# Performance work log

Measured on AMD Instinct MI355X. Metric: run time of the kernel, lower is better.

The kernel has to match this reference:

```python
"""Hybrid parallel-head-group backbone block for a latent diffusion / flow-matching generator.

Each layer: adaLN modulation -> RMSNorm -> one combined input projection whose columns feed three head groups
(multi-head latent attention with 2-D axial rotary key, 2-D neighbourhood attention with relative position bias,
Fourier token mixing) -> concatenation -> one output projection -> gated residual; then adaLN -> RMSNorm -> gated
MLP with centred depthwise convolution -> gated residual. Context tokens are an un-noised prefix processed by the
same weights (modulated by c_ctx), reading only context tokens; latent tokens read latent + context tokens.

Inputs: x (BATCH, SEQ, D_MODEL), c (BATCH, D_MODEL), ctx (BATCH, CTX_LEN, D_MODEL), c_ctx (D_MODEL,),
per-layer weights stacked on a leading DEPTH axis, g_final (D_MODEL,).
Output: latent stream (BATCH, SEQ, D_MODEL).
"""
import jax, jax.numpy as jnp
from jax import lax
import numpy as np

D_MODEL = 2048
BATCH = 4
SEQ = 4096
DEPTH = 2

GRID_W = 64
CTX_LEN = 256
EPS = 1e-6

MLA_HEADS = 8
MLA_NOPE = 128
MLA_ROPE = 64
MLA_V = 128
MLA_Q_RANK = 512
MLA_KV_RANK = 512
MLA_SCALE = (MLA_NOPE + MLA_ROPE) ** -0.5
ROPE_BASE = 10000.0

NA_HEADS = 4
NA_HEAD_DIM = 128
NA_KH = 8
NA_KW = 16
NA_SCALE = NA_HEAD_DIM ** -0.5

FN_GROUPS = 4
FN_CH = 128

MLA_WIDTH = MLA_HEADS * MLA_V
NA_WIDTH = NA_HEADS * NA_HEAD_DIM
FN_WIDTH = FN_GROUPS * FN_CH
MIX_WIDTH = MLA_WIDTH + NA_WIDTH + FN_WIDTH
IN_SPLITS = (MLA_Q_RANK, MLA_KV_RANK, MLA_ROPE, NA_WIDTH, NA_WIDTH, NA_WIDTH, FN_WIDTH)
IN_COLS = sum(IN_SPLITS)

D_FF = 5632
CONV_W = 3
Q_BLOCK = 128


def rmsnorm(x, g):
    xf = x.astype(jnp.float32)
    y = xf * lax.rsqrt(jnp.mean(xf * xf, axis=-1, keepdims=True) + EPS)
    return (y * g.astype(jnp.float32)).astype(x.dtype)


def split_columns(u):
    offs = np.cumsum(IN_SPLITS)[:-1].tolist()
    return jnp.split(u, offs, axis=-1)


def axial_angles(rows, cols):
    n = MLA_ROPE // 4
    freqs = ROPE_BASE ** (-jnp.arange(n, dtype=jnp.float32) / n)
    ang_r = rows.astype(jnp.float32)[:, None, None] * freqs
    ang_c = cols.astype(jnp.float32)[:, None, None] * freqs
    return ang_r, ang_c


def rotate(x, ang):
    n = x.shape[-1] // 2
    x1, x2 = x[..., :n], x[..., n:]
    cos, sin = jnp.cos(ang).astype(x.dtype), jnp.sin(ang).astype(x.dtype)
    return jnp.concatenate([x1 * cos - x2 * sin, x2 * cos + x1 * sin], axis=-1)


def axial_rope(x, ang_r, ang_c):
    h = x.shape[-1] // 2
    return jnp.concatenate([rotate(x[..., :h], ang_r), rotate(x[..., h:], ang_c)], axis=-1)


def mla_qkv(c_q, c_kv, k_r, g_q, w_uq, g_kv, w_ukv, angles):
    B, L, _ = c_q.shape
    q = (rmsnorm(c_q, g_q) @ w_uq).reshape(B, L, MLA_HEADS, MLA_NOPE + MLA_ROPE)
    kv = (rmsnorm(c_kv, g_kv) @ w_ukv).reshape(B, L, MLA_HEADS, MLA_NOPE + MLA_V)
    q_nope, q_rope = q[..., :MLA_NOPE], q[..., MLA_NOPE:]
    k_nope, v = kv[..., :MLA_NOPE], kv[..., MLA_NOPE:]
    k_rope = k_r[:, :, None, :]
    if angles is not None:
        q_rope = axial_rope(q_rope, *angles)
        k_rope = axial_rope(k_rope, *angles)
    q = jnp.concatenate([q_nope, q_rope], axis=-1)
    k = jnp.concatenate([k_nope, jnp.broadcast_to(k_rope, (B, L, MLA_HEADS, MLA_ROPE))], axis=-1)
    return q, k, v


def blocked_attention(q, k, v, scale):
    B, L, H, dq = q.shape
    dv = v.shape[-1]
    nb = L // Q_BLOCK
    qb = q.reshape(B, nb, Q_BLOCK, H, dq).transpose(1, 0, 2, 3, 4)

    def one_block(qi):
        s = jnp.einsum('bqhd,bkhd->bhqk', qi, k, preferred_element_type=jnp.float32) * scale
        p = jax.nn.softmax(s, axis=-1).astype(v.dtype)
        return jnp.einsum('bhqk,bkhd->bqhd', p, v)

    o = lax.map(one_block, qb)
    return o.transpose(1, 0, 2, 3, 4).reshape(B, L, H * dv)


def neighborhood_attention(q, k, v, k_ctx, v_ctx, rpb):
    B, S, H, d = q.shape
    rows = S // GRID_W
    kh = min(NA_KH, rows)
    qg = q.reshape(B, rows, GRID_W, H, d)
    kg = k.reshape(B, rows, GRID_W, H, d)
    vg = v.reshape(B, rows, GRID_W, H, d)
    w_idx = jnp.arange(GRID_W)
    col_start = jnp.clip(w_idx - NA_KW // 2, 0, GRID_W - NA_KW)
    col_idx = col_start[:, None] + jnp.arange(NA_KW)
    rel_col = col_idx - w_idx[:, None] + (NA_KW - 1)
    nwin = kh * NA_KW

    def one_row(r):
        rs = jnp.clip(r - kh // 2, 0, rows - kh)
        q_r = lax.dynamic_index_in_dim(qg, r, axis=1, keepdims=False)
        k_rows = lax.dynamic_slice_in_dim(kg, rs, kh, axis=1)
        v_rows = lax.dynamic_slice_in_dim(vg, rs, kh, axis=1)
        k_win = k_rows[:, :, col_idx]
        v_win = v_rows[:, :, col_idx]
        rel_row = rs + jnp.arange(kh) - r + (NA_KH - 1)
        bias = rpb[:, rel_row[None, :, None], rel_col[:, None, :]]
        s_win = jnp.einsum('bwhd,bawjhd->bhwaj', q_r, k_win, preferred_element_type=jnp.float32) * NA_SCALE
        s_win = s_win + bias.astype(jnp.float32)
        s_ctx = jnp.einsum('bwhd,bchd->bhwc', q_r, k_ctx, preferred_element_type=jnp.float32) * NA_SCALE
        s = jnp.concatenate([s_win.reshape(B, H, GRID_W, nwin), s_ctx], axis=-1)
        p = jax.nn.softmax(s, axis=-1).astype(v.dtype)
        p_win = p[..., :nwin].reshape(B, H, GRID_W, kh, NA_KW)
        p_ctx = p[..., nwin:]
        return (jnp.einsum('bhwaj,bawjhd->bwhd', p_win, v_win)
                + jnp.einsum('bhwc,bchd->bwhd', p_ctx, v_ctx))

    o = lax.map(one_row, jnp.arange(rows))
    return o.transpose(1, 0, 2, 3, 4).reshape(B, S, H * d)


def fourier_mix(f, w_fnet):
    B, L, _ = f.shape
    fg = f.reshape(B, L, FN_GROUPS, FN_CH).astype(jnp.float32)
    spec = jnp.fft.fft2(fg, axes=(1, 3), norm='ortho').real.astype(f.dtype)
    return jnp.einsum('blgc,gcd->blgd', spec, w_fnet).reshape(B, L, FN_WIDTH)


def conv_ffn(h, w_up, conv_w, conv_b, w_down):
    L = h.shape[1]
    u = h @ w_up
    up = jnp.pad(u, ((0, 0), (CONV_W // 2, CONV_W // 2), (0, 0)))
    u = sum(up[:, j:j + L] * conv_w[j] for j in range(CONV_W)) + conv_b
    gate, val = jnp.split(u, 2, axis=-1)
    return (jax.nn.silu(gate) * val) @ w_down


def heads(t, n_heads):
    B, L, _ = t.shape
    return t.reshape(B, L, n_heads, -1)


def setup_inputs(seed: int = 0) -> dict:
    key = jax.random.key(seed)
    ks = jax.random.split(key, 24)
    D = D_MODEL

    def nrm(k, shape, scale):
        return jax.random.normal(k, shape, jnp.float32) * scale

    return {
        'x': nrm(ks[0], (BATCH, SEQ, D), 1.0),
        'c': nrm(ks[1], (BATCH, D), 1.0),
        'ctx': nrm(ks[2], (BATCH, CTX_LEN, D), 1.0),
        'c_ctx': nrm(ks[3], (D,), 1.0),
        'w_mod': nrm(ks[4], (DEPTH, D, 6 * D), D ** -0.5),
        'b_mod': nrm(ks[5], (DEPTH, 6 * D), 0.02),
        'g_attn': 1.0 + nrm(ks[6], (DEPTH, D), 0.02),
        'g_ffn': 1.0 + nrm(ks[7], (DEPTH, D), 0.02),
        'w_in': nrm(ks[8], (DEPTH, D, IN_COLS), D ** -0.5),
        'g_q': 1.0 + nrm(ks[9], (DEPTH, MLA_Q_RANK), 0.02),
        'w_uq': nrm(ks[10], (DEPTH, MLA_Q_RANK, MLA_HEADS * (MLA_NOPE + MLA_ROPE)), MLA_Q_RANK ** -0.5),
        'g_kv': 1.0 + nrm(ks[11], (DEPTH, MLA_KV_RANK), 0.02),
        'w_ukv': nrm(ks[12], (DEPTH, MLA_KV_RANK, MLA_HEADS * (MLA_NOPE + MLA_V)), MLA_KV_RANK ** -0.5),
        'na_rpb': nrm(ks[13], (DEPTH, NA_HEADS, 2 * NA_KH - 1, 2 * NA_KW - 1), 0.1),
        'w_fnet': nrm(ks[14], (DEPTH, FN_GROUPS, FN_CH, FN_CH), FN_CH ** -0.5),
        'w_out': nrm(ks[15], (DEPTH, MIX_WIDTH, D), MIX_WIDTH ** -0.5),
        'w_up': nrm(ks[16], (DEPTH, D, 2 * D_FF), D ** -0.5),
        'conv_w': nrm(ks[17], (DEPTH, CONV_W, 2 * D_FF), CONV_W ** -0.5),
        'conv_b': nrm(ks[18], (DEPTH, 2 * D_FF), 0.02),
        'w_down': nrm(ks[19], (DEPTH, D_FF, D), D_FF ** -0.5),
        'g_final': 1.0 + nrm(ks[20], (D,), 0.02),
    }


def reference(x, c, ctx, c_ctx, w_mod, b_mod, g_attn, g_ffn, w_in, g_q, w_uq, g_kv, w_ukv,
              na_rpb, w_fnet, w_out, w_up, conv_w, conv_b, w_down, g_final):
    S = x.shape[1]
    pos = jnp.arange(S)
    angles = axial_angles(pos // GRID_W, pos % GRID_W)
    xc = ctx
    mod_in = jax.nn.silu(c)
    modc_in = jax.nn.silu(c_ctx)

    for l in range(DEPTH):
        ctx_out = l < DEPTH - 1
        sh1, sc1, gt1, sh2, sc2, gt2 = jnp.split((mod_in @ w_mod[l] + b_mod[l])[:, None, :], 6, axis=-1)
        csh1, csc1, cgt1, csh2, csc2, cgt2 = jnp.split(modc_in @ w_mod[l] + b_mod[l], 6, axis=-1)

        h = rmsnorm(x, g_attn[l]) * (1 + sc1) + sh1
        hc = rmsnorm(xc, g_attn[l]) * (1 + csc1) + csh1
        cq, ckv, kr, qn, kn, vn, f = split_columns(h @ w_in[l])
        cq_c, ckv_c, kr_c, qn_c, kn_c, vn_c, f_c = split_columns(hc @ w_in[l])

        q_m, k_m, v_m = mla_qkv(cq, ckv, kr, g_q[l], w_uq[l], g_kv[l], w_ukv[l], angles)
        q_mc, k_mc, v_mc = mla_qkv(cq_c, ckv_c, kr_c, g_q[l], w_uq[l], g_kv[l], w_ukv[l], None)
        o_mla = blocked_attention(q_m, jnp.concatenate([k_m, k_mc], axis=1),
                                  jnp.concatenate([v_m, v_mc], axis=1), MLA_SCALE)
        kn_c, vn_c = heads(kn_c, NA_HEADS), heads(vn_c, NA_HEADS)
        o_na = neighborhood_attention(heads(qn, NA_HEADS), heads(kn, NA_HEADS), heads(vn, NA_HEADS),
                                      kn_c, vn_c, na_rpb[l])
        o_fn = fourier_mix(f, w_fnet[l])
        x = x + gt1 * (jnp.concatenate([o_mla, o_na, o_fn], axis=-1) @ w_out[l])

        if ctx_out:
            o_mla_c = blocked_attention(q_mc, k_mc, v_mc, MLA_SCALE)
            o_na_c = blocked_attention(heads(qn_c, NA_HEADS), kn_c, vn_c, NA_SCALE)
            o_fn_c = fourier_mix(f_c, w_fnet[l])
            xc = xc + cgt1 * (jnp.concatenate([o_mla_c, o_na_c, o_fn_c], axis=-1) @ w_out[l])

        h2 = rmsnorm(x, g_ffn[l]) * (1 + sc2) + sh2
        x = x + gt2 * conv_ffn(h2, w_up[l], conv_w[l], conv_b[l], w_down[l])
        if ctx_out:
            h2c = rmsnorm(xc, g_ffn[l]) * (1 + csc2) + csh2
            xc = xc + cgt2 * conv_ffn(h2c, w_up[l], conv_w[l], conv_b[l], w_down[l])

    return rmsnorm(x, g_final)
```

## Files before the change

### kernel.hip

```cpp
#include <hip/hip_runtime.h>
#include <hip/hip_cooperative_groups.h>
#include <cstdio>
namespace cg = cooperative_groups;

#define LAS __attribute__((address_space(3)))
#define DI __device__ __forceinline__
typedef unsigned short bf16_t;
typedef short bf16x8 __attribute__((ext_vector_type(8)));
typedef short s16x4 __attribute__((ext_vector_type(4)));
typedef float f32x4 __attribute__((ext_vector_type(4)));
typedef float f32x2 __attribute__((ext_vector_type(2)));
typedef float f32x16 __attribute__((ext_vector_type(16)));
typedef unsigned u32x4 __attribute__((ext_vector_type(4)));
typedef unsigned u32x2 __attribute__((ext_vector_type(2)));
typedef __bf16 bfv2 __attribute__((ext_vector_type(2)));

constexpr int D = 2048, NB = 4, SEQ = 4096, CTXL = 256, ML = NB * SEQ, MC = NB * CTXL, MT = ML + MC;
constexpr int INC = 3136, UC = 3328;
constexpr int U_CQ = 0, U_CKV = 512, U_QN = 1024, U_KN = 1536, U_VN = 2048, U_F = 2560, U_KR = 3072;
constexpr int DFF = 5632, KEYS = SEQ + CTXL;
constexpr float EPS = 1e-6f, LOG2E = 1.4426950408889634f;
constexpr int NT = 512;
constexpr int LDS_BYTES = 136 * 1024;

constexpr size_t al(size_t x) { return (x + 255) & ~(size_t)255; }
constexpr size_t WS_WIN = 0;
constexpr size_t WS_WUQ = WS_WIN + al((size_t)2 * UC * D * 2);
constexpr size_t WS_WUKV = WS_WUQ + al((size_t)2 * 1536 * 512 * 2);
constexpr size_t WS_WOUT = WS_WUKV + al((size_t)2 * 4096 * 512 * 2);
constexpr size_t WS_WUP = WS_WOUT + al((size_t)2 * D * D * 2);
constexpr size_t WS_WDN = WS_WUP + al((size_t)2 * 2 * DFF * D * 2);
constexpr size_t WS_WC = WS_WDN + al((size_t)2 * D * DFF * 2);
constexpr size_t WS_DFTC = WS_WC + al((size_t)2 * 1024 * 512 * 2);
constexpr size_t WS_TRIG = WS_DFTC + al((size_t)256 * 512 * 2);
constexpr size_t WS_ROPE = WS_TRIG + al(4096 * 8);
constexpr size_t WS_MOD = WS_ROPE + al(64 * 16 * 8);
constexpr size_t WS_CTR = WS_MOD + al((size_t)2 * 5 * 12288 * 4);
constexpr size_t WS_X = WS_CTR + 256;
// ... 298 lines not shown
                    f32x4 w[2][4];
#pragma unroll
                    for (int t = 0; t < 3; ++t) w[bj][t] = *(const f32x4*)(cw + (size_t)t * 2 * DFF + bj * DFF + cg_);
                    w[bj][3] = *(const f32x4*)(cb + bj * DFF + cg_);
#pragma unroll
                    for (int m = 0; m < 4; ++m) {
                        const int tok = tok0 + 16 * m + fr; const int msk = tok < ML ? 4095 : 255;
                        const bool hu = (tok & msk) != 0, hd = ((tok + 1) & msk) != 0;
                        f32x4 r = acc[ai][bj][m][n] * w[bj][1] + w[bj][3];
#pragma unroll
                        for (int j = 0; j < 4; ++j) {
                            const float su = (m > 0 && fr == 15) ? acc[ai][bj][(m + 3) & 3][n][j] : acc[ai][bj][m][n][j];
                            const float sd = (m < 3 && fr == 0) ? acc[ai][bj][(m + 1) & 3][n][j] : acc[ai][bj][m][n][j];
                            const float uu = dpp_ror1(su), dd = dpp_ror15(sd);
                            r[j] += hu ? uu * w[bj][0][j] : 0.f; r[j] += hd ? dd * w[bj][2][j] : 0.f; }
                        if (bj == 0) {
#pragma unroll
                            for (int j = 0; j < 4; ++j) o[m][j] = r[j] * __builtin_amdgcn_rcpf(1.f + __builtin_amdgcn_exp2f(-LOG2E * r[j]));
                        } else o[m] = o[m] * r;
                    }
                }
#pragma unroll
                for (int m = 0; m < 4; ++m) { const int li = 16 * m + fr, tok = tok0 + li;
                    if (li >= 1 && li <= 62 && tok < Mq) { u32x2 v; v.x = pk2(o[m][0], o[m][1]); v.y = pk2(o[m][2], o[m][3]);
                        *(u32x2*)(ACT + (size_t)tok * DFF + cg_) = v; } }
            }
        }
    }
};

struct Frame {
    LAS unsigned char* lds; unsigned char* ldsg; int tid, lane, wave, G, vcu;
    const Params& P; unsigned char* ws;
    DI const float* inp(int i) const { return P.in[i]; }
    DI int nrep(int d) const { int n = 1 + d; asm volatile("" : "+s"(n)); return n; }
    DI void refresh() { int t = threadIdx.x; asm volatile("" : "+v"(t)); tid = t; lane = t & 63; wave = __builtin_amdgcn_readfirstlane(t >> 6);
        unsigned char* w = P.ws; asm volatile("" : "+s"(w)); ws = w;
        int g = gridDim.x, bx = blockIdx.x; asm volatile("" : "+s"(g), "+s"(bx)); G = g; vcu = (g % 8 == 0) ? (bx % 8) * (g / 8) + bx / 8 : bx; }
};

DI void p_mod(const Frame& F) {
    float* sv = (float*)F.ldsg; float* red = sv + 5 * 2048;
    const float* c = F.inp(1); const float* cc = F.inp(3);
    for (int i = F.tid; i < 5 * 2048; i += NT) { const int r = i >> 11, k = i & 2047; const float v = r < 4 ? c[r * 2048 + k] : cc[k]; sv[i] = v / (1.f + __expf(-v)); }
    __syncthreads();
    float* mod = (float*)(F.ws + WS_MOD);
    for (int tile = F.vcu; tile < 768; tile += F.G) {
        const int l = tile / 384, colb = (tile % 384) * 32, cl = F.tid & 31, kg = F.tid >> 5;
        const float* w = F.inp(4) + (size_t)l * 2048 * 12288 + colb + cl;
        float a0 = 0.f, a1 = 0.f, a2 = 0.f, a3 = 0.f, a4 = 0.f;
#pragma unroll 16
        for (int k = kg * 128; k < kg * 128 + 128; ++k) { const float wv = __builtin_nontemporal_load(w + (size_t)k * 12288); a0 += sv[k] * wv; a1 += sv[2048 + k] * wv; a2 += sv[4096 + k] * wv; a3 += sv[6144 + k] * wv; a4 += sv[8192 + k] * wv; }
        float* rp = red + (kg * 32 + cl) * 5; rp[0] = a0; rp[1] = a1; rp[2] = a2; rp[3] = a3; rp[4] = a4;
        __syncthreads();
        if (F.tid < 160) { const int r = F.tid >> 5; float s = 0.f;
#pragma unroll
            for (int q = 0; q < 16; ++q) s += red[(q * 32 + cl) * 5 + r];
            mod[(size_t)(l * 5 + r) * 12288 + colb + cl] = s + F.inp(5)[l * 12288 + colb + cl]; }
        __syncthreads();
    }
}
DI void p_tables(const Frame& F) {
    const int gt = F.vcu * NT + F.tid, gn = F.G * NT;
    f32x2* t4096 = (f32x2*)F.ldsg;
    __syncthreads();
    for (int i = F.tid; i < 4096; i += NT) { f32x2 v; v.x = cospif((float)i / 2048.f); v.y = sinpif((float)i / 2048.f); t4096[i] = v; }
    __syncthreads();
    f32x2* rope = (f32x2*)(F.ws + WS_ROPE);
    for (int i = gt; i < 1024; i += gn) { const int pos = i >> 4, k = i & 15; const float fr = powf(10000.f, -(float)k / 16.f); const float a = (float)pos * fr; f32x2 v; v.x = cosf(a); v.y = sinf(a); rope[i] = v; }
    if (gt < 32) ((unsigned*)(F.ws + WS_CTR))[gt] = 0u;
    if (F.tid == 0) *(float**)(F.ws + WS_CTR + 128) = F.P.out;
    bf16_t* dc = (bf16_t*)F.P.out + (size_t)4096 * 8192;
    for (int i = gt; i < 256 * 512; i += gn) { const int lp = i >> 9, cc = i & 511, part = cc >> 8, l = cc & 255; const f32x2 t = t4096[((lp * l) & 255) * 16];
        dc[i] = f2bf((part ? -t.y : t.x) * (1.f / 16.f)); }
    bf16_t* wc = (bf16_t*)(F.ws + WS_WC); const float* wf = F.inp(14);
    for (int i = gt; i < 2 * 4 * 2 * 128 * 128; i += gn) {
        const int d = i & 127, cch = (i >> 7) & 127, part = (i >> 14) & 1, g = (i >> 15) & 3, l = i >> 17;
        const float* wp = wf + ((size_t)(l * 4 + g) * 128) * 128 + d; float sacc = 0.f;
        for (int c2 = 0; c2 < 128; ++c2) { const f32x2 t = t4096[((cch * c2) & 127) * 32]; sacc += (part ? t.y : t.x) * wp[(size_t)c2 * 128]; }
        sacc *= 0.08838834764831845f;
        bf16_t* row = wc + ((size_t)l * 1024 + (g * 2 + part) * 128 + d) * 512;
#pragma unroll
        for (int g2 = 0; g2 < 4; ++g2) row[g2 * 128 + cch] = (g2 == g) ? f2bf(sacc) : (bf16_t)0;
    }
    bf16_t* dft = (bf16_t*)F.P.out;
    for (int ch = gt; ch < 4096 * 1024; ch += gn) { const int lp = ch >> 10, c8 = ch & 1023, part = c8 >> 9, l0 = (c8 & 511) * 8; f32x4 a, b;
#pragma unroll
        for (int j = 0; j < 4; ++j) { const f32x2 t0 = t4096[(lp * (l0 + j)) & 4095], t1 = t4096[(lp * (l0 + 4 + j)) & 4095];
            a[j] = (part ? -t0.y : t0.x) * (1.f / 64.f); b[j] = (part ? -t1.y : t1.x) * (1.f / 64.f); }
        *(u32x4*)(dft + (size_t)lp * 8192 + part * 4096 + l0) = pk8(a, b); }
    __syncthreads();
}
struct CvDesc { const float* src; const float* kscale; bf16_t* dst; int K, Nsrc, Ndst, mapid, ntiles; };
DI int cv_map(int mapid, int n) {
    if (mapid == 1) return n < 1024 ? n : (n < 3072 ? n + 64 : (n < 3136 ? n - 2048 : -1));
    if (mapid == 2) { const int which = n >> 10, h = (n >> 7) & 7, j = n & 127; return h * 256 + which * 128 + j; }
    if (mapid == 3) { const int pn = n >> 8, bj = (n >> 7) & 1, q = n & 127; return bj * DFF + pn * 128 + q; }
    return n;
}
DI CvDesc cv_desc(const Frame& F, int m) {
    const int l = m / 6, j = m % 6; CvDesc d; d.kscale = nullptr; d.mapid = 0;
    if (j == 0) { d.src = F.inp(8) + (size_t)l * D * INC; d.K = D; d.Nsrc = INC; d.dst = (bf16_t*)(F.ws + WS_WIN) + (size_t)l * UC * D; d.Ndst = UC; d.mapid = 1; }
    else if (j == 1) { d.src = F.inp(10) + (size_t)l * 512 * 1536; d.K = 512; d.Nsrc = 1536; d.dst = (bf16_t*)(F.ws + WS_WUQ) + (size_t)l * 1536 * 512; d.Ndst = 1536; d.kscale = F.inp(9) + l * 512; }
    else if (j == 2) { d.src = F.inp(12) + (size_t)l * 512 * 2048; d.K = 512; d.Nsrc = 2048; d.dst = (bf16_t*)(F.ws + WS_WUKV) + (size_t)l * 2048 * 512; d.Ndst = 2048; d.kscale = F.inp(11) + l * 512; d.mapid = 2; }
    else if (j == 3) { d.src = F.inp(15) + (size_t)l * D * D; d.K = D; d.Nsrc = D; d.dst = (bf16_t*)(F.ws + WS_WOUT) + (size_t)l * D * D; d.Ndst = D; }
    else if (j == 4) { d.src = F.inp(16) + (size_t)l * D * 2 * DFF; d.K = D; d.Nsrc = 2 * DFF; d.dst = (bf16_t*)(F.ws + WS_WUP) + (size_t)l * 2 * DFF * D; d.Ndst = 2 * DFF; d.mapid = 3; }
    else { d.src = F.inp(19) + (size_t)l * DFF * D; d.K = DFF; d.Nsrc = D; d.dst = (bf16_t*)(F.ws + WS_WDN) + (size_t)l * D * DFF; d.Ndst = D; }
    d.ntiles = (d.Ndst / 128) * (d.K / 64); return d;
}
struct CvTile { const float* src; const float* kscale; bf16_t* dst; int K, Nsrc, sc0, sc1, n0, k0; bool ok; };
DI CvTile cv_tile(const Frame& F, int t) {
    CvTile r; r.ok = false;
    for (int m = 0; m < 12; ++m) { const CvDesc d = cv_desc(F, m);
        if (t < d.ntiles) { const int ntn = d.Ndst / 128; r.n0 = (t % ntn) * 128; r.k0 = (t / ntn) * 64; r.src = d.src; r.kscale = d.kscale; r.dst = d.dst; r.K = d.K; r.Nsrc = d.Nsrc;
            r.sc0 = cv_map(d.mapid, r.n0); r.sc1 = cv_map(d.mapid, r.n0 + 64); r.ok = true; return r; }
        t -= d.ntiles; }
    return r;
}
DI void cv_load(const Frame& F, const CvTile& t, f32x4 (&r)[4]) {
#pragma unroll
    for (int h = 0; h < 2; ++h) { const int sc = h ? t.sc1 : t.sc0;
#pragma unroll
        for (int p = 0; p < 2; ++p) { const int kk = p * 32 + (F.tid >> 4);
            f32x4 v = {0.f, 0.f, 0.f, 0.f};
            if (sc >= 0) { v = __builtin_nontemporal_load((const f32x4*)(t.src + (size_t)(t.k0 + kk) * t.Nsrc + sc + (F.tid & 15) * 4)); if (t.kscale) v *= t.kscale[t.k0 + kk]; }
            r[h * 2 + p] = v; } }
}
DI void p_convert(const Frame& F) {
    float* ts = (float*)F.ldsg;
    int t = F.vcu; CvTile cur = cv_tile(F, t); f32x4 r[4]; int buf = 0;
    if (cur.ok) cv_load(F, cur, r);
    while (cur.ok) {
        float* tb = ts + buf * (2 * 64 * 65);
#pragma unroll
        for (int h = 0; h < 2; ++h)
#pragma unroll
            for (int p = 0; p < 2; ++p) { const int kk = p * 32 + (F.tid >> 4); float* q = tb + h * (64 * 65) + kk * 65 + (F.tid & 15) * 4;
                q[0] = r[h * 2 + p][0]; q[1] = r[h * 2 + p][1]; q[2] = r[h * 2 + p][2]; q[3] = r[h * 2 + p][3]; }
        __syncthreads();
        const CvTile nxt = cv_tile(F, t + F.G);
        if (nxt.ok) cv_load(F, nxt, r);
#pragma unroll
        for (int h = 0; h < 2; ++h) { const int n = F.tid >> 3, kc = F.tid & 7; const float* q = tb + h * (64 * 65) + n; f32x4 a, b;
#pragma unroll
            for (int j = 0; j < 4; ++j) { a[j] = q[(kc * 8 + j) * 65]; b[j] = q[(kc * 8 + 4 + j) * 65]; }
            *(u32x4*)(cur.dst + (size_t)(cur.n0 + h * 64 + n) * cur.K + cur.k0 + kc * 8) = pk8(a, b); }
        buf ^= 1; t += F.G; cur = nxt;
    }
    __syncthreads();
}

DI void norm_phase(const Frame& F, const float* xl, const float* xc, int M, const float* g, const float* modl, int sh_off, int sc_off, bf16_t* H, float* outf) {
    const int gw = F.vcu * 8 + F.wave, nw = F.G * 8;
    for (int row = gw; row < M; row += nw) {
        const float* xr = row < ML ? xl + (size_t)row * D : xc + (size_t)(row - ML) * D;
        f32x4 v[8]; float ss = 0.f;
#pragma unroll
        for (int i = 0; i < 4; ++i) { v[2 * i] = *(const f32x4*)(xr + i * 512 + F.lane * 8); v[2 * i + 1] = *(const f32x4*)(xr + i * 512 + F.lane * 8 + 4); ss += sq4(v[2 * i]) + sq4(v[2 * i + 1]); }
#pragma unroll
        for (int o = 32; o >= 1; o >>= 1) ss += shx(ss, o, F.lane);
        const float rs = __builtin_amdgcn_rsqf(ss * (1.f / 2048.f) + EPS);
        const int midx = row < ML ? (row >> 12) : 4;
#pragma unroll
        for (int i = 0; i < 4; ++i) { const int col = i * 512 + F.lane * 8;
            const f32x4 g0 = *(const f32x4*)(g + col), g1 = *(const f32x4*)(g + col + 4);
            if (outf) { *(f32x4*)(outf + (size_t)row * D + col) = v[2 * i] * rs * g0; *(f32x4*)(outf + (size_t)row * D + col + 4) = v[2 * i + 1] * rs * g1; }
            else { const float* mp = modl + (size_t)midx * 12288 + col;
                const f32x4 s0 = *(const f32x4*)(mp + sc_off), s1 = *(const f32x4*)(mp + sc_off + 4), h0 = *(const f32x4*)(mp + sh_off), h1 = *(const f32x4*)(mp + sh_off + 4);
                *(u32x4*)(H + (size_t)row * D + col) = pk8(v[2 * i] * rs * g0 * (1.f + s0) + h0, v[2 * i + 1] * rs * g1 * (1.f + s1) + h1); } }
    }
}

struct AttnItem {
    const bf16_t* q; const bf16_t* kn; const bf16_t* kr; const bf16_t* vt; bf16_t* o;
    int ldq, ldk, ldo, lat_row0, ctx_row0, t0, ntl, nctx, mode, r0, hn;
};
template <int DQ>
DI void attn_item(const Frame& F, const AttnItem& it, const float* rpb_lds) {
    constexpr int KP = DQ + 8, VP = 72, KS = DQ / 16;
    constexpr int KBYTES = 64 * KP * 2, VBYTES = 128 * VP * 2, BUF = KBYTES + VBYTES;
    LAS unsigned char* base = F.lds;
    int tid = threadIdx.x; asm volatile("" : "+v"(tid));
    const int lane = tid & 63, w = __builtin_amdgcn_readfirstlane(tid >> 6), qq = lane & 31, hh = lane >> 5;
    const int ntile = it.ntl + it.nctx;
    u32x4 rk[2], rr, rv[2];
    auto gload = [&](int ti) {
        int rowb, vcol;
        if (ti < it.ntl) { const int kt = it.t0 + ti; rowb = it.lat_row0 + kt * 64; vcol = kt * 64; } else { const int j = ti - it.ntl; rowb = it.ctx_row0 + j * 64; vcol = SEQ + j * 64; }
#pragma unroll
        for (int i = 0; i < 2; ++i) { const int id = tid + i * NT; rk[i] = *(const u32x4*)(it.kn + (size_t)(rowb + (id >> 4)) * it.ldk + (id & 15) * 8);
            rv[i] = *(const u32x4*)(it.vt + (size_t)(id >> 3) * KEYS + vcol + (id & 7) * 8); }
        if (DQ == 192) rr = *(const u32x4*)(it.kr + (size_t)(rowb + (tid >> 3)) * UC + (tid & 7) * 8);
    };
    auto lstore = [&](int buf) {
        LAS unsigned char* kb = base + buf * BUF; LAS unsigned char* vb = kb + KBYTES;
#pragma unroll
        for (int i = 0; i < 2; ++i) { const int id = tid + i * NT; *(LAS u32x4*)(kb + ((id >> 4) * KP + (id & 15) * 8) * 2) = rk[i];
            *(LAS u32x4*)(vb + ((id >> 3) * VP + (id & 7) * 8) * 2) = rv[i]; }
        if (DQ == 192) *(LAS u32x4*)(kb + ((tid >> 3) * KP + 128 + (tid & 7) * 8) * 2) = rr;
    };
    bf16x8 qf[KS];
    { const bf16_t* qp = it.q + (size_t)(32 * w + qq) * it.ldq + 8 * hh;
#pragma unroll
        for (int ks = 0; ks < KS; ++ks) qf[ks] = *(const bf16x8*)(qp + 16 * ks); }
    f32x16 o[4];
#pragma unroll
    for (int db = 0; db < 4; ++db)
#pragma unroll
        for (int i = 0; i < 16; ++i) o[db][i] = 0.f;
    float mrun = -INFINITY, lrun = 0.f;
    const int r = it.r0 + (w >> 1), wq = 32 * (w & 1) + qq;
    const int rs = min(max(r - 4, 0), 56), cs = min(max(wq - 8, 0), 48);

    __syncthreads();
    gload(0); lstore(0);
    if (ntile > 1) gload(1);
    __syncthreads();
    for (int ti = 0; ti < ntile; ++ti) {
        const int buf = ti & 1;
        const bool lat = ti < it.ntl; const int krow = it.t0 + ti;
        const bool active = !(it.mode == 1 && lat && (krow < rs || krow > rs + 7));
        if (active) {
            LAS unsigned char* kb = base + buf * BUF; LAS unsigned char* vb = kb + KBYTES;
            f32x16 s[2];
#pragma unroll
            for (int blk = 0; blk < 2; ++blk) {
#pragma unroll
                for (int i = 0; i < 16; ++i) s[blk][i] = 0.f;
#pragma unroll
                for (int ks = 0; ks < KS; ++ks) { const bf16x8 a = *(const LAS bf16x8*)(kb + ((32 * blk + qq) * KP + 16 * ks + 8 * hh) * 2);
                    s[blk] = __builtin_amdgcn_mfma_f32_32x32x16_bf16(a, qf[ks], s[blk], 0, 0, 0); }
            }
            if (it.mode == 1 && lat) {
                const float* bp = rpb_lds + it.hn * 465 + (krow - r + 7) * 31 - wq + 15;
#pragma unroll
                for (int blk = 0; blk < 2; ++blk)
#pragma unroll
                    for (int i = 0; i < 16; ++i) { const int kc = 32 * blk + (i & 3) + 8 * (i >> 2) + 4 * hh; const bool ok = kc >= cs && kc < cs + 16;
                        const int kcc = ok ? kc : cs; s[blk][i] = ok ? s[blk][i] + bp[kcc] : -INFINITY; }
            }
            float mx = s[0][0];
#pragma unroll
            for (int blk = 0; blk < 2; ++blk)
#pragma unroll
                for (int i = 0; i < 16; ++i) mx = fmaxf(mx, s[blk][i]);
            mx = fmaxf(mx, shx(mx, 32, lane));
            const float mnew = fmaxf(mrun, mx), alpha = __builtin_amdgcn_exp2f(mrun - mnew);
            mrun = mnew;
            float ps = 0.f;
#pragma unroll
            for (int blk = 0; blk < 2; ++blk)
#pragma unroll
                for (int i = 0; i < 16; ++i) { const float p = __builtin_amdgcn_exp2f(s[blk][i] - mnew); s[blk][i] = p; ps += p; }
            lrun = lrun * alpha + ps;
            if (__builtin_amdgcn_ballot_w64(alpha != 1.f) != 0ull) {
#pragma unroll
                for (int db = 0; db < 4; ++db)
#pragma unroll
                    for (int i = 0; i < 16; ++i) o[db][i] *= alpha;
            }
#pragma unroll
            for (int blk = 0; blk < 2; ++blk)
#pragma unroll
                for (int s2 = 0; s2 < 2; ++s2) {
                    u32x4 pw; pw.x = pk2(s[blk][8 * s2], s[blk][8 * s2 + 1]); pw.y = pk2(s[blk][8 * s2 + 2], s[blk][8 * s2 + 3]);
                    pw.z = pk2(s[blk][8 * s2 + 4], s[blk][8 * s2 + 5]); pw.w = pk2(s[blk][8 * s2 + 6], s[blk][8 * s2 + 7]);
                    const bf16x8 pf = __builtin_bit_cast(bf16x8, pw);
#pragma unroll
                    for (int db = 0; db < 4; ++db) { LAS unsigned char* vp = vb + ((32 * db + qq) * VP + 32 * blk + 16 * s2 + 4 * hh) * 2;
                        const u32x2 v0 = *(const LAS u32x2*)vp, v1 = *(const LAS u32x2*)(vp + 16);
                        u32x4 vv; vv.x = v0.x; vv.y = v0.y; vv.z = v1.x; vv.w = v1.y;
                        o[db] = __builtin_amdgcn_mfma_f32_32x32x16_bf16(__builtin_bit_cast(bf16x8, vv), pf, o[db], 0, 0, 0); }
                }
        }
        if (ti + 1 < ntile) lstore(buf ^ 1);
        if (ti + 2 < ntile) gload(ti + 2);
        __syncthreads();
    }
    const float lt = lrun + shx(lrun, 32, lane), inv = 1.f / lt;
    bf16_t* op = it.o + (size_t)(32 * w + qq) * it.ldo + 4 * hh;
#pragma unroll
    for (int db = 0; db < 4; ++db)
#pragma unroll
        for (int ig = 0; ig < 4; ++ig) { u32x2 v; v.x = pk2(o[db][4 * ig] * inv, o[db][4 * ig + 1] * inv); v.y = pk2(o[db][4 * ig + 2] * inv, o[db][4 * ig + 3] * inv);
            *(u32x2*)(op + 32 * db + 8 * ig) = v; }
}

DI void mixer_attention(const Frame& F, int layer, int cidx) {
    const int nitems = layer == 0 ? 816 : 768;
    bf16_t* U = (bf16_t*)(F.ws + WS_U); bf16_t* Q = (bf16_t*)(F.ws + WS_Q); bf16_t* KN = (bf16_t*)(F.ws + WS_KN);
    bf16_t* VT = (bf16_t*)(F.ws + WS_VT); bf16_t* VNT = (bf16_t*)(F.ws + WS_VNT); bf16_t* CAT = (bf16_t*)(F.ws + WS_CAT);
    unsigned* ctr = (unsigned*)(F.ws + WS_CTR) + cidx;
    float* rpb = (float*)(F.ldsg + 100 * 1024);
    volatile int* slot = (volatile int*)(F.ldsg + 100 * 1024 + 8192);
    __syncthreads();
    for (int i = F.tid; i < 4 * 465; i += NT) rpb[i] = F.inp(13)[layer * 4 * 465 + i] * LOG2E;
    for (;;) {
        __syncthreads();
        if (F.tid == 0) *slot = (int)atomicAdd(ctr, 1u);
        __syncthreads();
        const int idx = *slot;
        if (idx >= nitems) break;
        AttnItem it; it.kr = nullptr; it.mode = 0; it.r0 = 0; it.hn = 0; it.nctx = 4;
        if (idx < 512 || (idx >= 768 && idx < 800)) {
            int b, h, row0;
            if (idx < 512) { b = idx >> 7; h = (idx >> 4) & 7; row0 = b * 4096 + (idx & 15) * 256; it.t0 = 0; it.ntl = 64; }
            else { const int j = idx - 768; b = j >> 3; h = j & 7; row0 = ML + b * 256; it.t0 = 0; it.ntl = 0; }
            it.q = Q + (size_t)row0 * 1536 + h * 192; it.ldq = 1536;
            it.kn = KN + h * 128; it.ldk = 1024; it.kr = U + U_KR;
            it.vt = VT + (size_t)(b * 8 + h) * 128 * KEYS;
            it.o = CAT + (size_t)row0 * D + h * 128; it.ldo = D;
            it.lat_row0 = b * 4096; it.ctx_row0 = ML + b * 256;
            attn_item<192>(F, it, rpb);
        } else {
            int b, hn, row0;
            if (idx < 768) { const int j = idx - 512; b = j >> 6; hn = (j >> 4) & 3; const int R = j & 15; row0 = b * 4096 + R * 256;
                const int rlo = max(4 * R - 4, 0), rhi = min(max(4 * R - 1, 0), 56) + 7; it.t0 = rlo; it.ntl = rhi - rlo + 1; it.mode = 1; it.r0 = 4 * R; it.hn = hn; }
            else { const int j = idx - 800; b = j >> 2; hn = j & 3; row0 = ML + b * 256; it.t0 = 0; it.ntl = 0; }
            it.q = U + (size_t)row0 * UC + U_QN + hn * 128; it.ldq = UC;
            it.kn = U + U_KN + hn * 128; it.ldk = UC;
            it.vt = VNT + (size_t)(b * 4 + hn) * 128 * KEYS;
            it.o = CAT + (size_t)row0 * D + 1024 + hn * 128; it.ldo = D;
            it.lat_row0 = b * 4096; it.ctx_row0 = ML + b * 256;
            attn_item<128>(F, it, rpb);
        }
    }
}

#ifndef PHMASK
#define PHMASK 0x7ff
#endif
#define PH(k) (((PHMASK) >> (k)) & 1)
#ifndef DUPMASK
#define DUPMASK 0x000
// ... 10 lines not shown
#define GSYNC() do { grid.sync(); F.refresh(); } while (0)
DI void layer_body(Frame& F, cg::grid_group& grid, const int l) {
        const int Mq = l == 0 ? MT : ML;
#define modl (mod + (size_t)l * 5 * 12288)
#define xl (l == 0 ? F.inp(0) : (const float*)X)
#define xc (l == 0 ? F.inp(2) : (const float*)(X + (size_t)ML * D))
        REP(1) {
        if (PH(1)) norm_phase(F, xl, xc, MT, F.inp(6) + l * D, modl, 0, 2048, H, nullptr);
        GSYNC(); }
        REP(2) {
        { pg8::Gemm g{H, (const bf16_t*)(F.ws + WS_WIN) + (size_t)l * UC * D, D, D, D, 0};
          pg8::Sched S; S.init(MT / 256, UC / 256, F.G, F.vcu, 0);
          EpiU E{U, SSQ, (bf16_t*)(F.ws + WS_VNT), rope, 0.08838834764831845f * LOG2E};
          if (PH(2)) pg8::gemm_phase(F.lds, g, S, E); }
        GSYNC(); }
        REP(3) {
        { int start = 0;
          { pg8::Gemm g{U + U_CQ, (const bf16_t*)(F.ws + WS_WUQ) + (size_t)l * 1536 * 512, UC, 512, 512, 0};
            pg8::Sched S; S.init(Mq / 256, 6, F.G, F.vcu, start); start += (Mq / 256) * 6;
            EpiQ E{(bf16_t*)(F.ws + WS_Q), SSQ, rope, 0.07216878364870323f * LOG2E};
            if (PH(3)) pg8::gemm_phase(F.lds, g, S, E); }
          { pg8::Gemm g{U + U_CKV, (const bf16_t*)(F.ws + WS_WUKV) + (size_t)l * 2048 * 512, UC, 512, 512, 0};
            pg8::Sched S; S.init(MT / 256, 8, F.G, F.vcu, start); start += (MT / 256) * 8;
            EpiKV E{(bf16_t*)(F.ws + WS_KN), (bf16_t*)(F.ws + WS_VT), SSQ};
            if (PH(4)) pg8::gemm_phase(F.lds, g, S, E); }
          { pg8::Gemm g{(const bf16_t*)(F.ws + WS_WC) + (size_t)l * 1024 * 512, U + U_F, 512, UC, 512, 0};
            pg8::Sched S; S.init(4, Mq / 256, F.G, F.vcu, start);
            EpiY E{(bf16_t*)(F.ws + WS_YT), (bf16_t*)(F.ws + WS_YTC)};
            if (PH(5)) pg8::gemm_phase(F.lds, g, S, E); } }
        GSYNC(); }
        REP(7) {
        if (F.vcu < 128 || (l == 0 && F.vcu < 136)) {
            const bool cx = F.vcu >= 128; const int ld = cx ? 512 : 8192;
            const bf16_t* dftp = *(const bf16_t* const*)(F.ws + WS_CTR + 128);
            pg8::Gemm g{dftp + (cx ? (size_t)4096 * 8192 : (size_t)0), (const bf16_t*)(F.ws + (cx ? WS_YTC : WS_YT)), ld, ld, ld, 0};
            pg8::OneUnit S; S.u.pm = cx ? 0 : (F.vcu & 15); S.u.pn = cx ? (F.vcu - 128) : (F.vcu >> 4); S.has = true;
            EpiF E{CAT, cx ? 1 : 0}; if (PH(6)) pg8::gemm_phase(F.lds, g, S, E); }
        if (PH(7)) mixer_attention(F, l, l + 2 * rep_);
        GSYNC(); }
        REP(8) {
        { pg8::Gemm g{CAT, (const bf16_t*)(F.ws + WS_WOUT) + (size_t)l * D * D, D, D, D, 0};
          pg8::Sched S; S.init(Mq / 256, 8, F.G, F.vcu, 0);
          EpiRes E{xl, xc, X, modl + 4096};
          if (PH(8)) pg8::gemm_phase(F.lds, g, S, E); }
        GSYNC(); }
        REP(4) {
        if (PH(1)) norm_phase(F, X, X + (size_t)ML * D, Mq, F.inp(7) + l * D, modl, 6144, 8192, H, nullptr);
        GSYNC(); }
        REP(10) {
        { pg8::Gemm g{Hbuf, (const bf16_t*)(F.ws + WS_WUP) + (size_t)l * 2 * DFF * D, D, D, D, 1};
          pg8::Sched S; S.init((Mq + 247) / 248, 44, F.G, F.vcu, 0);
          EpiConv E{(bf16_t*)(F.ws + WS_ACT), F.inp(17) + (size_t)l * 3 * 2 * DFF, F.inp(18) + (size_t)l * 2 * DFF, Mq};
          if (PH(10)) pg8::gemm_phase(F.lds, g, S, E); }
        GSYNC(); }
        { pg8::Gemm g{(const bf16_t*)(F.ws + WS_ACT), (const bf16_t*)(F.ws + WS_WDN) + (size_t)l * D * DFF, DFF, DFF, DFF, 0};
          pg8::Sched S; S.init(Mq / 256, 8, F.G, F.vcu, 0);
          EpiRes E{X, X + (size_t)ML * D, X, modl + 10240};
          if (PH(9)) pg8::gemm_phase(F.lds, g, S, E); }
        GSYNC();

}

__global__ void __launch_bounds__(NT) fwd_megakernel(Params p) {
    extern __shared__ __attribute__((aligned(16))) unsigned char lds_raw[];
    cg::grid_group grid = cg::this_grid();
    const int tid_ = threadIdx.x, G_ = gridDim.x, bx_ = blockIdx.x;
    Frame F{(LAS unsigned char*)lds_raw, lds_raw, tid_, tid_ & 63, __builtin_amdgcn_readfirstlane(tid_ >> 6), G_, (G_ % 8 == 0) ? (bx_ % 8) * (G_ / 8) + bx_ / 8 : bx_, p, p.ws};
    REP(0) { if (PH(0)) { p_mod(F);
    p_tables(F);
    p_convert(F); }
    GSYNC(); }

    for (int l = 0; l < 2; ++l) layer_body(F, grid, l);
    if (PH(1)) norm_phase(F, X, X, ML, F.inp(20), nullptr, 0, 0, nullptr, p.out);
}
#undef Hbuf
#undef H
#undef X
#undef U
#undef SSQ
#undef CAT
#undef mod
#undef rope
#undef modl
#undef xl
#undef xc


extern "C" void kernel_launch(void* const* d_in, const int* in_sizes, int n_in, void* d_out, int out_size, void* d_ws, size_t ws_size, hipStream_t stream) {
    static int grid_blocks = 0;
    if (!grid_blocks) {
        int dev = 0, cus = 0, per_cu = 0;
        hipGetDevice(&dev);
        hipDeviceGetAttribute(&cus, hipDeviceAttributeMultiprocessorCount, dev);
        hipFuncSetAttribute((const void*)fwd_megakernel, hipFuncAttributeMaxDynamicSharedMemorySize, LDS_BYTES);
        hipOccupancyMaxActiveBlocksPerMultiprocessor(&per_cu, (const void*)fwd_megakernel, NT, LDS_BYTES);
        if (per_cu < 1) { fprintf(stderr, "occupancy query says %d blocks/CU\n", per_cu); per_cu = 1; }
        grid_blocks = cus;
        if (ws_size < WS_END) fprintf(stderr, "workspace too small: %zu < %zu\n", ws_size, (size_t)WS_END);
    }
    Params p{};
    for (int i = 0; i < 21; ++i) p.in[i] = (const float*)d_in[i];
    p.out = (float*)d_out; p.ws = (unsigned char*)d_ws;
    void* args[] = {&p};
    hipError_t e = hipLaunchCooperativeKernel((const void*)fwd_megakernel, dim3(grid_blocks), dim3(NT), args, LDS_BYTES, stream);
    if (e != hipSuccess) fprintf(stderr, "cooperative launch failed: %s (grid %d)\n", hipGetErrorString(e), grid_blocks);
}
// ... 1 lines not shown
```

Before: 5.991 ms.

## Software-pipeline attention tiles with wave-group split and triple-buffered V

Restructures the attention item loop into separate QK and softmax/PV stages. Half the waves (group B) store and prefetch the next tile between the two stages, the other half after them. V moves to a triple-buffered LDS layout, and K and V fragment loads are register double-buffered with sched barriers around the MFMAs. It also makes the first two attention items per block statically assigned instead of taken from the atomic counter, and switches several scratch pointers from generic to explicit LDS address space. The added buffering raises LDS and register pressure, and the split sync pattern between wave groups could misbehave if the buffer indexing is wrong.

Result: no change. 5.918 ms (-1.2%).

```diff
diff --git a/kernel.hip b/kernel.hip
--- a/kernel.hip
+++ b/kernel.hip
@@ -4,6 +4,8 @@
 namespace cg = cooperative_groups;
 
 #define LAS __attribute__((address_space(3)))
+#define GAS __attribute__((address_space(1)))
+template <class T> __device__ __forceinline__ T* as_global(T* p) { return p; }
 #define DI __device__ __forceinline__
 typedef unsigned short bf16_t;
 typedef short bf16x8 __attribute__((ext_vector_type(8)));
@@ -368,15 +370,16 @@
 struct Frame {
     LAS unsigned char* lds; unsigned char* ldsg; int tid, lane, wave, G, vcu;
     const Params& P; unsigned char* ws;
-    DI const float* inp(int i) const { return P.in[i]; }
+    DI const float* inp(int i) const { return as_global(P.in[i]); }
+    DI float* outp() const { return as_global(P.out); }
     DI int nrep(int d) const { int n = 1 + d; asm volatile("" : "+s"(n)); return n; }
     DI void refresh() { int t = threadIdx.x; asm volatile("" : "+v"(t)); tid = t; lane = t & 63; wave = __builtin_amdgcn_readfirstlane(t >> 6);
-        unsigned char* w = P.ws; asm volatile("" : "+s"(w)); ws = w;
+        long z = 0; asm volatile("" : "+s"(z)); ws = P.ws + z;
         int g = gridDim.x, bx = blockIdx.x; asm volatile("" : "+s"(g), "+s"(bx)); G = g; vcu = (g % 8 == 0) ? (bx % 8) * (g / 8) + bx / 8 : bx; }
 };
 
 DI void p_mod(const Frame& F) {
-    float* sv = (float*)F.ldsg; float* red = sv + 5 * 2048;
+    LAS float* sv = (LAS float*)F.lds; LAS float* red = sv + 5 * 2048;
     const float* c = F.inp(1); const float* cc = F.inp(3);
     for (int i = F.tid; i < 5 * 2048; i += NT) { const int r = i >> 11, k = i & 2047; const float v = r < 4 ? c[r * 2048 + k] : cc[k]; sv[i] = v / (1.f + __expf(-v)); }
     __syncthreads();
@@ -387,7 +390,7 @@
         float a0 = 0.f, a1 = 0.f, a2 = 0.f, a3 = 0.f, a4 = 0.f;
 #pragma unroll 16
         for (int k = kg * 128; k < kg * 128 + 128; ++k) { const float wv = __builtin_nontemporal_load(w + (size_t)k * 12288); a0 += sv[k] * wv; a1 += sv[2048 + k] * wv; a2 += sv[4096 + k] * wv; a3 += sv[6144 + k] * wv; a4 += sv[8192 + k] * wv; }
-        float* rp = red + (kg * 32 + cl) * 5; rp[0] = a0; rp[1] = a1; rp[2] = a2; rp[3] = a3; rp[4] = a4;
+        LAS float* rp = red + (kg * 32 + cl) * 5; rp[0] = a0; rp[1] = a1; rp[2] = a2; rp[3] = a3; rp[4] = a4;
         __syncthreads();
         if (F.tid < 160) { const int r = F.tid >> 5; float s = 0.f;
 #pragma unroll
@@ -398,15 +401,15 @@
 }
 DI void p_tables(const Frame& F) {
     const int gt = F.vcu * NT + F.tid, gn = F.G * NT;
-    f32x2* t4096 = (f32x2*)F.ldsg;
+    LAS f32x2* t4096 = (LAS f32x2*)F.lds;
     __syncthreads();
     for (int i = F.tid; i < 4096; i += NT) { f32x2 v; v.x = cospif((float)i / 2048.f); v.y = sinpif((float)i / 2048.f); t4096[i] = v; }
     __syncthreads();
     f32x2* rope = (f32x2*)(F.ws + WS_ROPE);
     for (int i = gt; i < 1024; i += gn) { const int pos = i >> 4, k = i & 15; const float fr = powf(10000.f, -(float)k / 16.f); const float a = (float)pos * fr; f32x2 v; v.x = cosf(a); v.y = sinf(a); rope[i] = v; }
     if (gt < 32) ((unsigned*)(F.ws + WS_CTR))[gt] = 0u;
-    if (F.tid == 0) *(float**)(F.ws + WS_CTR + 128) = F.P.out;
-    bf16_t* dc = (bf16_t*)F.P.out + (size_t)4096 * 8192;
+    if (F.tid == 0) *(float**)(F.ws + WS_CTR + 128) = F.outp();
+    bf16_t* dc = (bf16_t*)F.outp() + (size_t)4096 * 8192;
     for (int i = gt; i < 256 * 512; i += gn) { const int lp = i >> 9, cc = i & 511, part = cc >> 8, l = cc & 255; const f32x2 t = t4096[((lp * l) & 255) * 16];
         dc[i] = f2bf((part ? -t.y : t.x) * (1.f / 16.f)); }
     bf16_t* wc = (bf16_t*)(F.ws + WS_WC); const float* wf = F.inp(14);
@@ -419,7 +422,7 @@
 #pragma unroll
         for (int g2 = 0; g2 < 4; ++g2) row[g2 * 128 + cch] = (g2 == g) ? f2bf(sacc) : (bf16_t)0;
     }
-    bf16_t* dft = (bf16_t*)F.P.out;
+    bf16_t* dft = (bf16_t*)F.outp();
     for (int ch = gt; ch < 4096 * 1024; ch += gn) { const int lp = ch >> 10, c8 = ch & 1023, part = c8 >> 9, l0 = (c8 & 511) * 8; f32x4 a, b;
 #pragma unroll
         for (int j = 0; j < 4; ++j) { const f32x2 t0 = t4096[(lp * (l0 + j)) & 4095], t1 = t4096[(lp * (l0 + 4 + j)) & 4095];
@@ -463,21 +466,21 @@
             r[h * 2 + p] = v; } }
 }
 DI void p_convert(const Frame& F) {
-    float* ts = (float*)F.ldsg;
+    LAS float* ts = (LAS float*)F.lds;
     int t = F.vcu; CvTile cur = cv_tile(F, t); f32x4 r[4]; int buf = 0;
     if (cur.ok) cv_load(F, cur, r);
     while (cur.ok) {
-        float* tb = ts + buf * (2 * 64 * 65);
+        LAS float* tb = ts + buf * (2 * 64 * 65);
 #pragma unroll
         for (int h = 0; h < 2; ++h)
 #pragma unroll
-            for (int p = 0; p < 2; ++p) { const int kk = p * 32 + (F.tid >> 4); float* q = tb + h * (64 * 65) + kk * 65 + (F.tid & 15) * 4;
+            for (int p = 0; p < 2; ++p) { const int kk = p * 32 + (F.tid >> 4); LAS float* q = tb + h * (64 * 65) + kk * 65 + (F.tid & 15) * 4;
                 q[0] = r[h * 2 + p][0]; q[1] = r[h * 2 + p][1]; q[2] = r[h * 2 + p][2]; q[3] = r[h * 2 + p][3]; }
         __syncthreads();
         const CvTile nxt = cv_tile(F, t + F.G);
         if (nxt.ok) cv_load(F, nxt, r);
 #pragma unroll
-        for (int h = 0; h < 2; ++h) { const int n = F.tid >> 3, kc = F.tid & 7; const float* q = tb + h * (64 * 65) + n; f32x4 a, b;
+        for (int h = 0; h < 2; ++h) { const int n = F.tid >> 3, kc = F.tid & 7; const LAS float* q = tb + h * (64 * 65) + n; f32x4 a, b;
 #pragma unroll
             for (int j = 0; j < 4; ++j) { a[j] = q[(kc * 8 + j) * 65]; b[j] = q[(kc * 8 + 4 + j) * 65]; }
             *(u32x4*)(cur.dst + (size_t)(cur.n0 + h * 64 + n) * cur.K + cur.k0 + kc * 8) = pk8(a, b); }
@@ -512,12 +515,13 @@
     int ldq, ldk, ldo, lat_row0, ctx_row0, t0, ntl, nctx, mode, r0, hn;
 };
 template <int DQ>
-DI void attn_item(const Frame& F, const AttnItem& it, const float* rpb_lds) {
+DI void attn_item(const Frame& F, const AttnItem& it, const LAS float* rpb_lds) {
     constexpr int KP = DQ + 8, VP = 72, KS = DQ / 16;
-    constexpr int KBYTES = 64 * KP * 2, VBYTES = 128 * VP * 2, BUF = KBYTES + VBYTES;
+    constexpr int KBYTES = 64 * KP * 2, VBYTES = 128 * VP * 2;
     LAS unsigned char* base = F.lds;
     int tid = threadIdx.x; asm volatile("" : "+v"(tid));
     const int lane = tid & 63, w = __builtin_amdgcn_readfirstlane(tid >> 6), qq = lane & 31, hh = lane >> 5;
+    const bool grpB = w >= 4;
     const int ntile = it.ntl + it.nctx;
     u32x4 rk[2], rr, rv[2];
     auto gload = [&](int ti) {
@@ -528,8 +532,8 @@
             rv[i] = *(const u32x4*)(it.vt + (size_t)(id >> 3) * KEYS + vcol + (id & 7) * 8); }
         if (DQ == 192) rr = *(const u32x4*)(it.kr + (size_t)(rowb + (tid >> 3)) * UC + (tid & 7) * 8);
     };
-    auto lstore = [&](int buf) {
-        LAS unsigned char* kb = base + buf * BUF; LAS unsigned char* vb = kb + KBYTES;
+    auto lstore = [&](int ti) {
+        LAS unsigned char* kb = base + (ti & 1) * KBYTES; LAS unsigned char* vb = base + 2 * KBYTES + (ti % 3) * VBYTES;
 #pragma unroll
         for (int i = 0; i < 2; ++i) { const int id = tid + i * NT; *(LAS u32x4*)(kb + ((id >> 4) * KP + (id & 15) * 8) * 2) = rk[i];
             *(LAS u32x4*)(vb + ((id >> 3) * VP + (id & 7) * 8) * 2) = rv[i]; }
@@ -544,74 +548,97 @@
     for (int db = 0; db < 4; ++db)
 #pragma unroll
         for (int i = 0; i < 16; ++i) o[db][i] = 0.f;
+    f32x16 s[2];
     float mrun = -INFINITY, lrun = 0.f;
     const int r = it.r0 + (w >> 1), wq = 32 * (w & 1) + qq;
     const int rs = min(max(r - 4, 0), 56), cs = min(max(wq - 8, 0), 48);
+    auto active = [&](int ti) { const int krow = it.t0 + ti; return !(it.mode == 1 && ti < it.ntl && (krow < rs || krow > rs + 7)); };
+    auto qk = [&](int ti) {
+        if (!active(ti)) return;
+        const int krow_l = (qq & 3) + 4 * ((qq >> 3) & 1) + 8 * ((qq >> 2) & 1) + 16 * (qq >> 4);
+        LAS unsigned char* kb = base + (ti & 1) * KBYTES + (krow_l * KP + 8 * hh) * 2;
+#pragma unroll
+        for (int blk = 0; blk < 2; ++blk)
+#pragma unroll
+            for (int i = 0; i < 16; ++i) s[blk][i] = 0.f;
+        bf16x8 kf[3][2];
+#pragma unroll
+        for (int p = 0; p < 2; ++p)
+#pragma unroll
+            for (int blk = 0; blk < 2; ++blk) kf[p][blk] = *(const LAS bf16x8*)(kb + (32 * blk * KP + 16 * p) * 2);
+#pragma unroll
+        for (int ks = 0; ks < KS; ++ks) {
+            if (ks + 2 < KS) {
+#pragma unroll
+                for (int blk = 0; blk < 2; ++blk) kf[(ks + 2) % 3][blk] = *(const LAS bf16x8*)(kb + (32 * blk * KP + 16 * (ks + 2)) * 2); }
+            __builtin_amdgcn_sched_barrier(0);
+#pragma unroll
+            for (int blk = 0; blk < 2; ++blk) s[blk] = __builtin_amdgcn_mfma_f32_32x32x16_bf16(kf[ks % 3][blk], qf[ks], s[blk], 0, 0, 0);
+            __builtin_amdgcn_sched_barrier(0);
+        }
+    };
+    auto smpv = [&](int ti) {
+        if (!active(ti)) return;
+        LAS unsigned char* vb = base + 2 * KBYTES + (ti % 3) * VBYTES;
+        if (it.mode == 1 && ti < it.ntl) {
+            const int krow = it.t0 + ti;
+            const LAS float* bp = rpb_lds + it.hn * 465 + (krow - r + 7) * 31 - wq + 15;
+#pragma unroll
+            for (int blk = 0; blk < 2; ++blk)
+#pragma unroll
+                for (int i = 0; i < 16; ++i) { const int kc = 32 * blk + (i & 3) + 4 * ((i >> 2) & 1) + 8 * hh + 16 * (i >> 3); const bool ok = kc >= cs && kc < cs + 16;
+                    const int kcc = ok ? kc : cs; s[blk][i] = ok ? s[blk][i] + bp[kcc] : -INFINITY; }
+        }
+        float mx = s[0][0];
+#pragma unroll
+        for (int blk = 0; blk < 2; ++blk)
+#pragma unroll
+            for (int i = 0; i < 16; ++i) mx = fmaxf(mx, s[blk][i]);
+        mx = fmaxf(mx, shx(mx, 32, lane));
+        const float mnew = fmaxf(mrun, mx), alpha = __builtin_amdgcn_exp2f(mrun - mnew);
+        mrun = mnew;
+        float ps = 0.f;
+#pragma unroll
+        for (int blk = 0; blk < 2; ++blk)
+#pragma unroll
+            for (int i = 0; i < 16; ++i) { const float p = __builtin_amdgcn_exp2f(s[blk][i] - mnew); s[blk][i] = p; ps += p; }
+        lrun = lrun * alpha + ps;
+        if (__builtin_amdgcn_ballot_w64(alpha != 1.f) != 0ull) {
+#pragma unroll
+            for (int db = 0; db < 4; ++db)
+#pragma unroll
+                for (int i = 0; i < 16; ++i) o[db][i] *= alpha;
+        }
+        LAS unsigned char* vq = vb + (qq * VP + 8 * hh) * 2;
+        auto vload = [&](int step, int db) { return *(const LAS bf16x8*)(vq + (32 * db * VP + 16 * step) * 2); };
+        bf16x8 vf[2][4];
+#pragma unroll
+        for (int db = 0; db < 4; ++db) vf[0][db] = vload(0, db);
+#pragma unroll
+        for (int st = 0; st < 4; ++st) {
+            if (st + 1 < 4) {
+#pragma unroll
+                for (int db = 0; db < 4; ++db) vf[(st + 1) & 1][db] = vload(st + 1, db); }
+            __builtin_amdgcn_sched_barrier(0);
+            const int blk = st >> 1, s2 = st & 1;
+            u32x4 pw; pw.x = pk2(s[blk][8 * s2], s[blk][8 * s2 + 1]); pw.y = pk2(s[blk][8 * s2 + 2], s[blk][8 * s2 + 3]);
+            pw.z = pk2(s[blk][8 * s2 + 4], s[blk][8 * s2 + 5]); pw.w = pk2(s[blk][8 * s2 + 6], s[blk][8 * s2 + 7]);
+            const bf16x8 pf = __builtin_bit_cast(bf16x8, pw);
+#pragma unroll
+            for (int db = 0; db < 4; ++db) o[db] = __builtin_amdgcn_mfma_f32_32x32x16_bf16(vf[st & 1][db], pf, o[db], 0, 0, 0);
+            __builtin_amdgcn_sched_barrier(0);
+        }
+    };
 
     __syncthreads();
     gload(0); lstore(0);
     if (ntile > 1) gload(1);
     __syncthreads();
     for (int ti = 0; ti < ntile; ++ti) {
-        const int buf = ti & 1;
-        const bool lat = ti < it.ntl; const int krow = it.t0 + ti;
-        const bool active = !(it.mode == 1 && lat && (krow < rs || krow > rs + 7));
-        if (active) {
-            LAS unsigned char* kb = base + buf * BUF; LAS unsigned char* vb = kb + KBYTES;
-            f32x16 s[2];
-#pragma unroll
-            for (int blk = 0; blk < 2; ++blk) {
-#pragma unroll
-                for (int i = 0; i < 16; ++i) s[blk][i] = 0.f;
-#pragma unroll
-                for (int ks = 0; ks < KS; ++ks) { const bf16x8 a = *(const LAS bf16x8*)(kb + ((32 * blk + qq) * KP + 16 * ks + 8 * hh) * 2);
-                    s[blk] = __builtin_amdgcn_mfma_f32_32x32x16_bf16(a, qf[ks], s[blk], 0, 0, 0); }
-            }
-            if (it.mode == 1 && lat) {
-                const float* bp = rpb_lds + it.hn * 465 + (krow - r + 7) * 31 - wq + 15;
-#pragma unroll
-                for (int blk = 0; blk < 2; ++blk)
-#pragma unroll
-                    for (int i = 0; i < 16; ++i) { const int kc = 32 * blk + (i & 3) + 8 * (i >> 2) + 4 * hh; const bool ok = kc >= cs && kc < cs + 16;
-                        const int kcc = ok ? kc : cs; s[blk][i] = ok ? s[blk][i] + bp[kcc] : -INFINITY; }
-            }
-            float mx = s[0][0];
-#pragma unroll
-            for (int blk = 0; blk < 2; ++blk)
-#pragma unroll
-                for (int i = 0; i < 16; ++i) mx = fmaxf(mx, s[blk][i]);
-            mx = fmaxf(mx, shx(mx, 32, lane));
-            const float mnew = fmaxf(mrun, mx), alpha = __builtin_amdgcn_exp2f(mrun - mnew);
-            mrun = mnew;
-            float ps = 0.f;
-#pragma unroll
-            for (int blk = 0; blk < 2; ++blk)
-#pragma unroll
-                for (int i = 0; i < 16; ++i) { const float p = __builtin_amdgcn_exp2f(s[blk][i] - mnew); s[blk][i] = p; ps += p; }
-            lrun = lrun * alpha + ps;
-            if (__builtin_amdgcn_ballot_w64(alpha != 1.f) != 0ull) {
-#pragma unroll
-                for (int db = 0; db < 4; ++db)
-#pragma unroll
-                    for (int i = 0; i < 16; ++i) o[db][i] *= alpha;
-            }
-#pragma unroll
-            for (int blk = 0; blk < 2; ++blk)
-#pragma unroll
-                for (int s2 = 0; s2 < 2; ++s2) {
-                    u32x4 pw; pw.x = pk2(s[blk][8 * s2], s[blk][8 * s2 + 1]); pw.y = pk2(s[blk][8 * s2 + 2], s[blk][8 * s2 + 3]);
-                    pw.z = pk2(s[blk][8 * s2 + 4], s[blk][8 * s2 + 5]); pw.w = pk2(s[blk][8 * s2 + 6], s[blk][8 * s2 + 7]);
-                    const bf16x8 pf = __builtin_bit_cast(bf16x8, pw);
-#pragma unroll
-                    for (int db = 0; db < 4; ++db) { LAS unsigned char* vp = vb + ((32 * db + qq) * VP + 32 * blk + 16 * s2 + 4 * hh) * 2;
-                        const u32x2 v0 = *(const LAS u32x2*)vp, v1 = *(const LAS u32x2*)(vp + 16);
-                        u32x4 vv; vv.x = v0.x; vv.y = v0.y; vv.z = v1.x; vv.w = v1.y;
-                        o[db] = __builtin_amdgcn_mfma_f32_32x32x16_bf16(__builtin_bit_cast(bf16x8, vv), pf, o[db], 0, 0, 0); }
-                }
-        }
-        if (ti + 1 < ntile) lstore(buf ^ 1);
-        if (ti + 2 < ntile) gload(ti + 2);
-        __syncthreads();
+        qk(ti);
+        if (grpB) { if (ti + 1 < ntile) lstore(ti + 1); if (ti + 2 < ntile) gload(ti + 2); __syncthreads(); }
+        smpv(ti);
+        if (!grpB) { if (ti + 1 < ntile) lstore(ti + 1); if (ti + 2 < ntile) gload(ti + 2); __syncthreads(); }
     }
     const float lt = lrun + shx(lrun, 32, lane), inv = 1.f / lt;
     bf16_t* op = it.o + (size_t)(32 * w + qq) * it.ldo + 4 * hh;
@@ -622,20 +649,27 @@
             *(u32x2*)(op + 32 * db + 8 * ig) = v; }
 }
 
+#ifndef MLAREP
+#define MLAREP 1
+#endif
 DI void mixer_attention(const Frame& F, int layer, int cidx) {
-    const int nitems = layer == 0 ? 816 : 768;
+    const int nitems = (layer == 0 ? 816 : 768) + 512 * (MLAREP - 1);
     bf16_t* U = (bf16_t*)(F.ws + WS_U); bf16_t* Q = (bf16_t*)(F.ws + WS_Q); bf16_t* KN = (bf16_t*)(F.ws + WS_KN);
     bf16_t* VT = (bf16_t*)(F.ws + WS_VT); bf16_t* VNT = (bf16_t*)(F.ws + WS_VNT); bf16_t* CAT = (bf16_t*)(F.ws + WS_CAT);
     unsigned* ctr = (unsigned*)(F.ws + WS_CTR) + cidx;
-    float* rpb = (float*)(F.ldsg + 100 * 1024);
-    volatile int* slot = (volatile int*)(F.ldsg + 100 * 1024 + 8192);
+    LAS float* rpb = (LAS float*)(F.lds + 112 * 1024);
+    volatile LAS int* slot = (volatile LAS int*)(F.lds + 112 * 1024 + 8192);
     __syncthreads();
     for (int i = F.tid; i < 4 * 465; i += NT) rpb[i] = F.inp(13)[layer * 4 * 465 + i] * LOG2E;
-    for (;;) {
-        __syncthreads();
-        if (F.tid == 0) *slot = (int)atomicAdd(ctr, 1u);
-        __syncthreads();
-        const int idx = *slot;
+    for (int step = 0;; ++step) {
+        int idx;
+        if (step < 2) idx = F.vcu + 256 * step;
+        else {
+            __syncthreads();
+            if (F.tid == 0) *slot = (int)atomicAdd(ctr, 1u);
+            __syncthreads();
+            idx = 512 + *slot;
+        }
         if (idx >= nitems) break;
         AttnItem it; it.kr = nullptr; it.mode = 0; it.r0 = 0; it.hn = 0; it.nctx = 4;
         if (idx < 512 || (idx >= 768 && idx < 800)) {
@@ -712,7 +746,7 @@
         REP(7) {
         if (F.vcu < 128 || (l == 0 && F.vcu < 136)) {
             const bool cx = F.vcu >= 128; const int ld = cx ? 512 : 8192;
-            const bf16_t* dftp = *(const bf16_t* const*)(F.ws + WS_CTR + 128);
+            long zo = 0; asm volatile("" : "+s"(zo)); const bf16_t* dftp = (const bf16_t*)F.P.out + zo;
             pg8::Gemm g{dftp + (cx ? (size_t)4096 * 8192 : (size_t)0), (const bf16_t*)(F.ws + (cx ? WS_YTC : WS_YT)), ld, ld, ld, 0};
             pg8::OneUnit S; S.u.pm = cx ? 0 : (F.vcu & 15); S.u.pn = cx ? (F.vcu - 128) : (F.vcu >> 4); S.has = true;
             EpiF E{CAT, cx ? 1 : 0}; if (PH(6)) pg8::gemm_phase(F.lds, g, S, E); }
@@ -752,7 +786,7 @@
     GSYNC(); }
 
     for (int l = 0; l < 2; ++l) layer_body(F, grid, l);
-    if (PH(1)) norm_phase(F, X, X, ML, F.inp(20), nullptr, 0, 0, nullptr, p.out);
+    if (PH(1)) norm_phase(F, X, X, ML, F.inp(20), nullptr, 0, 0, nullptr, F.outp());
 }
 #undef Hbuf
 #undef H
```
